# Kernel tuning notes

Hardware: AMD Instinct MI355X
Metric: run time of the kernel (lower is better)

The kernel has to match this reference:

```python
import jax, jax.numpy as jnp
from jax import lax
import numpy as np


D_MODEL = 1024
BATCH = 8
SEQ = 4096
DEPTH = 4

GRID_W = 64
CTX_LEN = 256
MIXER_KINDS = ('rwkv7', 'rglru', 'natten')
RMS_EPS = 1e-6

RW_HEAD_DIM = 64
RW_HEADS = D_MODEL // RW_HEAD_DIM
RW_LORA = 64
RW_GN_EPS = 64e-5

LRU_WIDTH = 1408
LRU_BLOCKS = 16
LRU_BLOCK_DIM = LRU_WIDTH // LRU_BLOCKS
LRU_CONV = 4
LRU_C = 8.0

NA_HEAD_DIM = 64
NA_HEADS = D_MODEL // NA_HEAD_DIM
NA_WIDTH = NA_HEADS * NA_HEAD_DIM
WIN_H = 8
WIN_W = 16
ROPE_THETA = 10000.0


def rms_norm(x, g, eps=RMS_EPS):
    xf = x.astype(jnp.float32)
    xf = xf * lax.rsqrt(jnp.mean(xf * xf, axis=-1, keepdims=True) + eps)
    return xf.astype(x.dtype) * g


def centred_shift(h):
    prev = jnp.pad(h[:, :-1], ((0, 0), (1, 0), (0, 0)))
    nxt = jnp.pad(h[:, 1:], ((0, 0), (0, 1), (0, 0)))
    return 0.5 * (prev + nxt)


def rwkv7_project(h, p):
    B, T, D = h.shape
    heads = lambda t: t.reshape(B, T, RW_HEADS, RW_HEAD_DIM)
    xx = centred_shift(h) - h
    mu = p['mu']
    xr, xw, xk, xv, xa, xg = [h + xx * mu[j] for j in range(6)]
    w_in = p['w_in']
    r = heads(xr @ w_in[0])
    k = heads(xk @ w_in[1])
    v = heads(xv @ w_in[2])
    gate = jax.nn.silu(xg @ w_in[3])
    k_k = p['k_ka'][0].reshape(RW_HEADS, RW_HEAD_DIM)
    k_a = p['k_ka'][1].reshape(RW_HEADS, RW_HEAD_DIM)
    kkf = (k * k_k).astype(jnp.float32)
    kk = (kkf / jnp.maximum(jnp.sqrt(jnp.sum(kkf * kkf, -1, keepdims=True)), 1e-12)).astype(k.dtype)
    b0, down, up = p['lora_b0'], p['lora_down'], p['lora_up']
    decay, a, k_dir = [], [], []
    for d in range(2):
        w_log = -jax.nn.softplus(-(b0[d, 0] + jnp.tanh(xw @ down[d, 0]) @ up[d, 0])) - 0.5
        a_d = heads(jax.nn.sigmoid(b0[d, 1] + (xa @ down[d, 1]) @ up[d, 1]))
        decay.append(heads(jnp.exp(-jnp.exp(w_log))))
        a.append(a_d)
        k_dir.append(k * (1.0 + (a_d - 1.0) * k_a))
    return dict(r=r, v=v, kk=kk, decay=decay, a=a, k=k_dir, gate=gate)


def rwkv7_scan(proj, d, s0, reverse):
    def step(S, inp):
        r_t, w_t, k_t, kk_t, a_t, v_t = inp
        sa = jnp.einsum('bhvk,bhk->bhv', S, -kk_t)
        S = (S * w_t[:, :, None, :] + sa[..., None] * (kk_t * a_t)[:, :, None, :]
             + v_t[..., None] * k_t[:, :, None, :])
        return S, jnp.einsum('bhvk,bhk->bhv', S, r_t)
    xs = tuple(jnp.moveaxis(t, 1, 0) for t in
               (proj['r'], proj['decay'][d], proj['k'][d], proj['kk'], proj['a'][d], proj['v']))
    s_final, ys = lax.scan(step, s0, xs, reverse=reverse)
    return jnp.moveaxis(ys, 0, 1), s_final


def rwkv7_output(proj, y, p):
    B, T, H, Dh = y.shape
    yf = y.astype(jnp.float32)
    mean = jnp.mean(yf, -1, keepdims=True)
    var = jnp.mean(jnp.square(yf - mean), -1, keepdims=True)
    yn = ((yf - mean) * lax.rsqrt(var + RW_GN_EPS)).astype(y.dtype).reshape(B, T, H * Dh)
    yn = yn * p['gn'][0] + p['gn'][1]
    r, v, r_k = proj['r'], proj['v'], p['r_k']
    bonus = (jnp.sum(r * proj['k'][0] * r_k, -1, keepdims=True)
             + jnp.sum(r * proj['k'][1] * r_k, -1, keepdims=True)) * v
    return ((yn + bonus.reshape(B, T, H * Dh)) * proj['gate']) @ p['w_out']


def rwkv7_mixer(h_l, h_c, p, ctx_out):
    proj_c = rwkv7_project(h_c, p)
    proj_l = rwkv7_project(h_l, p)
    s0 = jnp.zeros((h_l.shape[0], RW_HEADS, RW_HEAD_DIM, RW_HEAD_DIM), h_l.dtype)
    ys_c, ys_l = [], []
    for d in range(2):
        rev = d == 1
        y_c, s_c = rwkv7_scan(proj_c, d, s0, rev)
        y_l, _ = rwkv7_scan(proj_l, d, s_c, rev)
        ys_c.append(y_c)
        ys_l.append(y_l)
    out_l = rwkv7_output(proj_l, ys_l[0] + ys_l[1], p)
    out_c = rwkv7_output(proj_c, ys_c[0] + ys_c[1], p) if ctx_out else None
    return out_l, out_c


def depthwise_conv_centred(x, w, b):
    T = x.shape[1]
    xp = jnp.pad(x, ((0, 0), (LRU_CONV // 2, LRU_CONV - 1 - LRU_CONV // 2), (0, 0)))
    out = b + xp[:, 0:T] * w[0]
    for j in range(1, LRU_CONV):
        out = out + xp[:, j:j + T] * w[j]
    return out


def block_diag(x, w, b):
    B, T, _ = x.shape
    xb = x.reshape(B, T, LRU_BLOCKS, LRU_BLOCK_DIM)
    return jnp.einsum('btnc,ncd->btnd', xb, w).reshape(B, T, LRU_WIDTH) + b


def rglru_coeffs(x, p, d):
    r = jax.nn.sigmoid(block_diag(x, p['gate_w'][d, 0], p['gate_b'][d, 0]))
    i = jax.nn.sigmoid(block_diag(x, p['gate_w'][d, 1], p['gate_b'][d, 1]))
    log_a = -LRU_C * r * jax.nn.softplus(-p['lam'][d])
    a = jnp.exp(log_a)
    b = jnp.sqrt(-jnp.expm1(2.0 * log_a)) * (i * x)
    return a, b


def linear_scan(a, b, h0, reverse):
    def combine(e1, e2):
        a1, b1 = e1
        a2, b2 = e2
        return a1 * a2, a2 * b1 + b2
    a_cum, b_cum = lax.associative_scan(combine, (a, b), axis=1, reverse=reverse)
    h = a_cum * h0[:, None, :] + b_cum
    final = h[:, 0] if reverse else h[:, -1]
    return h, final


def rglru_mixer(h_l, h_c, p, ctx_out):
    def pre(h):
        z = h @ p['w_in']
        xr, g = z[..., :LRU_WIDTH], z[..., LRU_WIDTH:]
        return depthwise_conv_centred(xr, p['conv_w'], p['conv_b']), jax.nn.silu(g)
    x_c, g_c = pre(h_c)
    x_l, g_l = pre(h_l)
    h0 = jnp.zeros((h_l.shape[0], LRU_WIDTH), h_l.dtype)
    hs_c, hs_l = [], []
    for d in range(2):
        rev = d == 1
        a, b = rglru_coeffs(x_c, p, d)
        hc, hc_final = linear_scan(a, b, h0, rev)
        a, b = rglru_coeffs(x_l, p, d)
        hl, _ = linear_scan(a, b, hc_final, rev)
        hs_c.append(hc)
        hs_l.append(hl)
    out_l = ((hs_l[0] + hs_l[1]) * g_l) @ p['w_out']
    out_c = ((hs_c[0] + hs_c[1]) * g_c) @ p['w_out'] if ctx_out else None
    return out_l, out_c


def axial_rope(x, row, col):
    half = x.shape[-1] // 2
    nfreq = half // 2
    inv = ROPE_THETA ** (-jnp.arange(nfreq, dtype=jnp.float32) / nfreq)
    def rot(xp, pos):
        ang = pos.astype(jnp.float32)[:, None] * inv
        cos = jnp.cos(ang)[None, :, None, :]
        sin = jnp.sin(ang)[None, :, None, :]
        x1, x2 = xp[..., :nfreq], xp[..., nfreq:]
        return jnp.concatenate([x1 * cos - x2 * sin, x1 * sin + x2 * cos], -1).astype(x.dtype)
    return jnp.concatenate([rot(x[..., :half], row), rot(x[..., half:], col)], -1)


def natten_mixer(h_l, h_c, p, ctx_out):
    B, T, _ = h_l.shape
    rows = T // GRID_W
    kh = min(WIN_H, rows)
    H, Dh = NA_HEADS, NA_HEAD_DIM
    scale = Dh ** -0.5

    def project(h):
        n = h.shape[1]
        q, k, v, g = jnp.split(h @ p['w_in'], 4, axis=-1)
        q = rms_norm(q.reshape(B, n, H, Dh), p['qk_g'][0])
        k = rms_norm(k.reshape(B, n, H, Dh), p['qk_g'][1])
        return q, k, v.reshape(B, n, H, Dh), jax.nn.silu(g)

    q_c, k_c, v_c, g_c = project(h_c)
    q_l, k_l, v_l, g_l = project(h_l)
    pos = jnp.arange(T)
    row, col = pos // GRID_W, pos % GRID_W
    q_rot = axial_rope(q_l, row, col)
    k_rot = axial_rope(k_l, row, col)
    to_rows = lambda t: jnp.moveaxis(t.reshape(B, rows, GRID_W, H, Dh), 1, 0)
    k_grid = k_rot.reshape(B, rows, GRID_W, H, Dh)
    v_grid = v_l.reshape(B, rows, GRID_W, H, Dh)

    cols = np.arange(GRID_W)
    c_start = np.clip(cols - WIN_W // 2, 0, GRID_W - WIN_W)
    col_ok = (cols[None, :] >= c_start[:, None]) & (cols[None, :] < c_start[:, None] + WIN_W)
    col_ok = jnp.asarray(col_ok)[:, None, :]
    dc_idx = np.clip(cols[None, :] - cols[:, None] + WIN_W - 1, 0, 2 * WIN_W - 2)
    n_band = kh * GRID_W

    def row_block(args):
        r, q_r, q_p = args
        start = jnp.clip(r - kh // 2, 0, rows - kh)
        k_band = lax.dynamic_slice_in_dim(k_grid, start, kh, axis=1)
        v_band = lax.dynamic_slice_in_dim(v_grid, start, kh, axis=1)
        s_band = jnp.einsum('bqhd,bikhd->bhqik', q_r, k_band).astype(jnp.float32) * scale
        dr_idx = start + jnp.arange(kh) - r + WIN_H - 1
        bias = p['rpb'][:, dr_idx[None, :, None], dc_idx[:, None, :]]
        s_band = jnp.where(col_ok, s_band + bias.astype(jnp.float32), -jnp.inf)
        s_band = s_band.reshape(B, H, GRID_W, n_band)
        s_ctx = jnp.einsum('bqhd,bchd->bhqc', q_p, k_c).astype(jnp.float32) * scale
        prob = jax.nn.softmax(jnp.concatenate([s_band, s_ctx], -1), axis=-1).astype(v_l.dtype)
        o = jnp.einsum('bhqj,bjhd->bqhd', prob[..., :n_band], v_band.reshape(B, n_band, H, Dh))
        return o + jnp.einsum('bhqc,bchd->bqhd', prob[..., n_band:], v_c)

    o = lax.map(row_block, (jnp.arange(rows), to_rows(q_rot), to_rows(q_l)))
    o = jnp.moveaxis(o, 0, 1).reshape(B, T, NA_WIDTH)
    out_l = (o * g_l) @ p['w_out']
    out_c = None
    if ctx_out:
        s = jnp.einsum('bqhd,bkhd->bhqk', q_c, k_c).astype(jnp.float32) * scale
        prob = jax.nn.softmax(s, axis=-1).astype(v_c.dtype)
        o_c = jnp.einsum('bhqk,bkhd->bqhd', prob, v_c).reshape(B, h_c.shape[1], NA_WIDTH)
        out_c = (o_c * g_c) @ p['w_out']
    return out_l, out_c


MIXERS = {'rwkv7': rwkv7_mixer, 'rglru': rglru_mixer, 'natten': natten_mixer}


def layer_forward(x, ctx, c_act, cctx_act, p, kind, ctx_out):
    mod_l = c_act @ p['ada_w'] + p['ada_b']
    mod_c = cctx_act @ p['ada_w'] + p['ada_b']
    shift_l, scale_l, gate_l = jnp.split(mod_l[:, None, :], 3, axis=-1)
    shift_c, scale_c, gate_c = jnp.split(mod_c, 3, axis=-1)
    h_l = rms_norm(x, p['norm_g']) * (1.0 + scale_l) + shift_l
    h_c = rms_norm(ctx, p['norm_g']) * (1.0 + scale_c) + shift_c
    y_l, y_c = MIXERS[kind](h_l, h_c, p, ctx_out)
    x = x + gate_l * y_l
    if ctx_out:
        ctx = ctx + gate_c * y_c
    return x, ctx


def _normal(key, shape, scale):
    return scale * jax.random.normal(key, shape, jnp.float32)


def _ada_params(ks, pre):
    return {
        pre + 'norm_g': 1.0 + _normal(ks[0], (D_MODEL,), 0.02),
# ... rest of the reference not shown
```

## Files before the change

kernel.hip:

```cpp
#include <hip/hip_runtime.h>
#include <hip/hip_cooperative_groups.h>
#include <cstdio>
#include <cstdint>
namespace cg = cooperative_groups;

#ifndef N_LAUNCH_MODE
#define N_LAUNCH_MODE 1
#endif

typedef unsigned short bf16_t;
typedef short bf16x8 __attribute__((ext_vector_type(8)));
typedef float f32x4 __attribute__((ext_vector_type(4)));
typedef float f32x16 __attribute__((ext_vector_type(16)));
typedef float f32x2 __attribute__((ext_vector_type(2)));
typedef unsigned u32x4 __attribute__((ext_vector_type(4)));
typedef unsigned u32x2 __attribute__((ext_vector_type(2)));

#define DEVI __device__ __forceinline__

constexpr int D = 1024, NB = 8, SEQ = 4096, CTX = 256;
constexpr int ML = NB * SEQ;
constexpr int MC = NB * CTX;
constexpr int MT = ML + MC;
constexpr int LW = 1408;
// ... 21 lines not shown
constexpr size_t OFF_W2OUT = OFF_W2IN + (size_t)4096 * 1024 * 2;
constexpr size_t OFF_XC = OFF_W2OUT + SZ_SQ;
constexpr size_t OFF_BON = OFF_XC + (size_t)MC * 1024 * 4;
constexpr size_t OFF_BIG = OFF_BON + (size_t)2 * MT * 16 * 4;
constexpr size_t OFF_HB = OFF_BIG;
constexpr size_t OFF_A0 = OFF_BIG + SZ_ACT;
constexpr size_t OFF_A1 = OFF_A0 + SZ_ACT;
constexpr size_t OFF_A2 = OFF_A1 + SZ_ACT;
constexpr size_t OFF_A3 = OFF_A2 + SZ_ACT;
constexpr size_t OFF_A4 = OFF_A3 + SZ_ACT;
constexpr size_t OFF_WD = OFF_A4 + SZ_ACT;
constexpr size_t OFF_AD = OFF_WD + (size_t)MT * 128 * 2;
constexpr size_t WS_END = OFF_AD + (size_t)MT * 128 * 2;
constexpr size_t SZ_LRU = (size_t)MT * LW * 2;
constexpr size_t OFF_HS0 = OFF_BIG;
constexpr size_t OFF_XR = OFF_BIG + SZ_LRU;
constexpr size_t OFF_GG = OFF_XR + SZ_LRU;
constexpr size_t OFF_HS1 = OFF_GG + SZ_LRU;
static_assert(OFF_HS1 + SZ_LRU <= WS_END, "lru overlay");
static_assert(WS_END <= (size_t)536870912, "ws");

struct Params {
  const float* in[45];
  float* out;
  char* ws;
  int ph_lo, ph_hi;
};

DEVI u32x4 mk4(unsigned a, unsigned b, unsigned c, unsigned d) { u32x4 r = {a, b, c, d}; return r; }
DEVI int opaque_tid() { int t = threadIdx.x; asm volatile("" : "+v"(t)); return t; }
DEVI float bf_lo(unsigned u) { return __uint_as_float(u << 16); }
DEVI float bf_hi(unsigned u) { return __uint_as_float(u & 0xffff0000u); }
DEVI float bf2f(bf16_t h) { return __uint_as_float(((unsigned)h) << 16); }
DEVI unsigned pk_bf16(float lo, float hi) { unsigned r; asm("v_cvt_pk_bf16_f32 %0, %1, %2" : "=v"(r) : "v"(lo), "v"(hi)); return r; }
DEVI bf16_t f2bf(float f) { return (bf16_t)(pk_bf16(f, 0.f) & 0xffffu); }
DEVI float wave_sum(float v) {
#pragma unroll
  for (int o = 32; o; o >>= 1) v += __shfl_xor(v, o);
  return v;
}
DEVI float sigmoidf_(float x) { return __builtin_amdgcn_rcpf(1.f + __expf(-x)); }
DEVI float siluf_(float x) { return x * __builtin_amdgcn_rcpf(1.f + __expf(-x)); }
DEVI float softplusf_(float x) { return fmaxf(x, 0.f) + __logf(1.f + __expf(-fabsf(x))); }
DEVI f32x16 mfma32(u32x4 a, u32x4 b, f32x16 c) {
  return __builtin_amdgcn_mfma_f32_32x32x16_bf16(__builtin_bit_cast(bf16x8, a), __builtin_bit_cast(bf16x8, b), c, 0, 0, 0);
}
DEVI f32x4 mfma16(u32x4 a, u32x4 b, f32x4 c) {
  return __builtin_amdgcn_mfma_f32_16x16x32_bf16(__builtin_bit_cast(bf16x8, a), __builtin_bit_cast(bf16x8, b), c, 0, 0, 0);
}
template <int CTRL> DEVI float dpp_f(float v) {
  return __int_as_float(__builtin_amdgcn_update_dpp(0, __float_as_int(v), CTRL, 0xf, 0xf, true));
}
DEVI float sum8(float v) {
  v += dpp_f<0xB1>(v);
  v += dpp_f<0x4E>(v);
  v += dpp_f<0x141>(v);
  return v;
}

#define XB_TMO      128
#define XB_XCNT(j)  (256  + 64 * (j))
#define XB_XSUB(j)  (1280 + 64 * (j))
#define XB_XGEN(j)  (2304 + 64 * (j))
#define XB_TOP      3328
#define XB_TOPGEN   3392
#define XCD_BAR_WORDS 3456
#define XB_SPIN_CAP (1u << 18)
// ... 224 lines not shown
struct ALPlain {
  const bf16_t* A; int lda;
  typedef u32x4 Regs;
  DEVI void stage(float*, int) const {}
  DEVI void issue(Regs& r, int row, int k) const { r = *(const u32x4*)(A + (size_t)row * lda + k); }
  DEVI u32x4 finish(const Regs& r, const float*, int) const { return r; }
};
struct ALMix {
  const bf16_t* H; const bf16_t* HS; const float* mu;
  struct Regs { u32x4 h, s; };
  DEVI void stage(float* sMu, int n0) const {
    const int grp = n0 >> 10;
    const int j = grp == 0 ? 0 : grp == 1 ? 2 : grp == 2 ? 3 : grp == 3 ? 5 : (n0 - 4096) < 128 ? 1 : 4;
    for (int e = threadIdx.x; e < 1024; e += NTHR) sMu[e] = mu[j * 1024 + e];
  }
  DEVI void issue(Regs& r, int row, int k) const {
    r.h = *(const u32x4*)(H + (size_t)row * 1024 + k);
    r.s = *(const u32x4*)(HS + (size_t)row * 1024 + k);
  }
  DEVI unsigned mix2(unsigned h, unsigned s, float m0, float m1) const {
    const float h0 = bf_lo(h), h1 = bf_hi(h), s0 = bf_lo(s), s1 = bf_hi(s);
    return pk_bf16(h0 + (s0 - h0) * m0, h1 + (s1 - h1) * m1);
  }
  DEVI u32x4 finish(const Regs& r, const float* sMu, int k) const {
    const float4 ma = *(const float4*)(sMu + k), mb = *(const float4*)(sMu + k + 4);
    u32x4 o;
    o.x = mix2(r.h.x, r.s.x, ma.x, ma.y); o.y = mix2(r.h.y, r.s.y, ma.z, ma.w);
    o.z = mix2(r.h.z, r.s.z, mb.x, mb.y); o.w = mix2(r.h.w, r.s.w, mb.z, mb.w);
    return o;
  }
};

template <class AL, class EP>
__device__ __forceinline__ void gemm_phase(char* lds, const bf16_t* __restrict__ Bt, int K, int mtiles, int ntiles, const AL al, const EP ep, int n_base = 0, bool reverse = false) {
  bf16_t* sA = (bf16_t*)lds;
  bf16_t* sB = (bf16_t*)(lds + 73728);
  float* sMu = (float*)(lds + 110592);
  const int tid = opaque_tid(), lane = tid & 63, wv = tid >> 6, wm = wv >> 1, wn = wv & 1;
  const int l31 = lane & 31, lh = lane >> 5;
  const int nk = K >> 6;
  const int ldrow = tid >> 3, ldk = (tid & 7) * 8;
  const int total = mtiles * ntiles;
  const int bid = reverse ? (int)(gridDim.x - 1 - blockIdx.x) : (int)blockIdx.x;
  const int nslots = gridDim.x >> 3, xcd = bid & 7, slot = bid >> 3;
  const int gm = 4 * ntiles;
  for (int chunk = xcd; chunk * nslots < total; chunk += 8) {
    const int tile = chunk * nslots + slot;
    if (tile >= total) break;
    const int grp = tile / gm, rem = tile - grp * gm;
    const int mt = grp * 4 + (rem & 3), nt = rem >> 2;
    const int m0 = mt * 256, n0 = n_base + nt * 128;
    __syncthreads();
    al.stage(sMu, n0);
    f32x16 acc[2][2];
#pragma unroll
    for (int a = 0; a < 2; ++a)
#pragma unroll
      for (int b = 0; b < 2; ++b)
#pragma unroll
        for (int r = 0; r < 16; ++r) acc[a][b][r] = 0.f;
    typename AL::Regs ar[4];
    u32x4 br[2];
#pragma unroll
    for (int i = 0; i < 4; ++i) al.issue(ar[i], m0 + ldrow + 64 * i, ldk);
#pragma unroll
    for (int i = 0; i < 2; ++i) br[i] = *(const u32x4*)(Bt + (size_t)(n0 + ldrow + 64 * i) * K + ldk);
    __syncthreads();
#pragma unroll
    for (int i = 0; i < 4; ++i) *(u32x4*)(sA + (ldrow + 64 * i) * 72 + ldk) = al.finish(ar[i], sMu, ldk);
#pragma unroll
    for (int i = 0; i < 2; ++i) *(u32x4*)(sB + (ldrow + 64 * i) * 72 + ldk) = br[i];
    __syncthreads();
    for (int kt = 0; kt < nk; ++kt) {
      const int cur = kt & 1;
      const bool more = (kt + 1) < nk;
      const int k0n = (kt + 1) * 64 + ldk;
      if (more) {
#pragma unroll
        for (int i = 0; i < 4; ++i) al.issue(ar[i], m0 + ldrow + 64 * i, k0n);
#pragma unroll
        for (int i = 0; i < 2; ++i) br[i] = *(const u32x4*)(Bt + (size_t)(n0 + ldrow + 64 * i) * K + k0n);
      }
      __builtin_amdgcn_sched_barrier(0);
      const bf16_t* a_ = sA + cur * (256 * 72);
// ... 81 lines not shown
      const int k0n = (kt + 1) * 64 + ldk;
      if (more) {
#pragma unroll
        for (int i = 0; i < 4; ++i) al.issue(ar[i], m0 + ldrow + 64 * i, k0n);
#pragma unroll
        for (int i = 0; i < 4; ++i) br[i] = *(const u32x4*)(Bt + (size_t)(n0 + ldrow + 64 * i) * K + k0n);
      }
      __builtin_amdgcn_sched_barrier(0);
      const bf16_t* a_ = sA + cur * (256 * 72);
      const bf16_t* b_ = sB + cur * (256 * 72);
#pragma unroll
      for (int kk = 0; kk < 4; ++kk) {
        u32x4 af[2];
#pragma unroll
        for (int mi = 0; mi < 2; ++mi) af[mi] = *(const u32x4*)(a_ + (wm * 64 + mi * 32 + l31) * 72 + kk * 16 + lh * 8);
#pragma unroll
        for (int ni = 0; ni < 4; ++ni) {
          const u32x4 bfr = *(const u32x4*)(b_ + (wn * 128 + ni * 32 + l31) * 72 + kk * 16 + lh * 8);
#pragma unroll
          for (int mi = 0; mi < 2; ++mi) acc[mi][ni] = mfma32(bfr, af[mi], acc[mi][ni]);
        }
      }
      __builtin_amdgcn_sched_barrier(0);
      if (more) {
        bf16_t* an = sA + (cur ^ 1) * (256 * 72);
        bf16_t* bn = sB + (cur ^ 1) * (256 * 72);
#pragma unroll
        for (int i = 0; i < 4; ++i) *(u32x4*)(an + (ldrow + 64 * i) * 72 + ldk) = al.finish(ar[i], sMu, k0n);
#pragma unroll
        for (int i = 0; i < 4; ++i) *(u32x4*)(bn + (ldrow + 64 * i) * 72 + ldk) = br[i];
      }
      __syncthreads();
    }
#pragma unroll
    for (int mi = 0; mi < 2; ++mi)
#pragma unroll
      for (int ni = 0; ni < 4; ++ni) {
#pragma unroll
        for (int q = 0; q < 4; ++q) {
          const int row = m0 + wm * 64 + mi * 32 + l31;
          const int col = n0 + wn * 128 + ni * 32 + 8 * q + 4 * lh;
          f32x4 v = {acc[mi][ni][4 * q], acc[mi][ni][4 * q + 1], acc[mi][ni][4 * q + 2], acc[mi][ni][4 * q + 3]};
          ep(row, col, v);
        }
        __builtin_amdgcn_sched_barrier(0);
      }
  }
}

DEVI void st_bf16x4(bf16_t* p, f32x4 v) { u32x2 o; o.x = pk_bf16(v[0], v[1]); o.y = pk_bf16(v[2], v[3]); *(u32x2*)p = o; }

struct EpRwkvIn {
  bf16_t *R, *K, *V, *G, *WD, *AD;
  DEVI void operator()(int row, int col, f32x4 v) const {
    const int grp = col >> 10;
    if (grp < 4) {
      const int c = col & 1023;
      bf16_t* dst = grp == 0 ? R : grp == 1 ? K : grp == 2 ? V : G;
      if (grp == 3) { v[0] = siluf_(v[0]); v[1] = siluf_(v[1]); v[2] = siluf_(v[2]); v[3] = siluf_(v[3]); }
      st_bf16x4(dst + (size_t)row * 1024 + c, v);
    } else {
      const int c = col - 4096;
      if (c < 128) {
#pragma unroll
        for (int i = 0; i < 4; ++i) { const float t = __expf(2.f * v[i]); v[i] = 1.f - 2.f / (t + 1.f); }
        st_bf16x4(WD + (size_t)row * 128 + c, v);
      } else st_bf16x4(AD + (size_t)row * 128 + (c - 128), v);
    }
  }
};
struct EpRes {
  const float* xl_src; const float* xc_src; float* xl_dst; float* xc_dst; const float* modL;
  DEVI void operator()(int row, int col, f32x4 v) const {
    const bool lat = row < ML;
    const size_t off = lat ? (size_t)row * 1024 + col : (size_t)(row - ML) * 1024 + col;
    const float* src = (lat ? xl_src : xc_src) + off;
    float* dst = (lat ? xl_dst : xc_dst) + off;
    const f32x4 g = *(const f32x4*)(modL + (lat ? (row >> 12) : 8) * 3072 + 2048 + col);
    f32x4 x = *(const f32x4*)src;
    x += g * v;
    *(f32x4*)dst = x;
  }
};
struct EpLruIn {
  bf16_t *XR, *GG;
  DEVI void operator()(int row, int col, f32x4 v) const {
    if (col < LW) st_bf16x4(XR + (size_t)row * LW + col, v);
    else { v[0] = siluf_(v[0]); v[1] = siluf_(v[1]); v[2] = siluf_(v[2]); v[3] = siluf_(v[3]); st_bf16x4(GG + (size_t)row * LW + (col - LW), v); }
  }
};
struct EpNatIn {
  bf16_t *Q, *K, *VT, *G;
  DEVI void operator()(int row, int col, f32x4 v) const {
    const int grp = col >> 10, c = col & 1023;
    if (grp == 0) st_bf16x4(Q + (size_t)row * 1024 + c, v);
    else if (grp == 1) st_bf16x4(K + (size_t)row * 1024 + c, v);
    else if (grp == 3) { v[0] = siluf_(v[0]); v[1] = siluf_(v[1]); v[2] = siluf_(v[2]); v[3] = siluf_(v[3]); st_bf16x4(G + (size_t)row * 1024 + c, v); }
    else {
      unsigned idx, T;
      if (row < ML) { const unsigned b = row >> 12, t = row & 4095; T = 4096u; idx = ((b * 1024u + (unsigned)c) << 12) + t; }
      else { const unsigned r2 = row - ML; const unsigned b = r2 >> 8, t = r2 & 255; T = 256u; idx = (unsigned)ML * 1024u + ((b * 1024u + (unsigned)c) << 8) + t; }
#pragma unroll
      for (int i = 0; i < 4; ++i) VT[idx + (unsigned)i * T] = f2bf(v[i]);
    }
  }
};

constexpr int SSTR = 388;
DEVI int rwkv_row(int b, int d, int s) {
  if (s < 256) return ML + b * 256 + (d ? 255 - s : s);
  const int t = s - 256;
  return b * 4096 + (d ? 4095 - t : t);
}

struct ScanRec { f32x4 n0, n1, r0, r1, w0, w1, k0, k1, d0, d1; f32x2 vv, cc; };
DEVI void scan_load(ScanRec& R, const float* rec, int sp, int row0) {
  R.n0 = *(const f32x4*)(rec + 8 * sp);        R.n1 = *(const f32x4*)(rec + 8 * sp + 4);
  R.r0 = *(const f32x4*)(rec + 64 + 8 * sp);   R.r1 = *(const f32x4*)(rec + 64 + 8 * sp + 4);
  R.w0 = *(const f32x4*)(rec + 128 + 8 * sp);  R.w1 = *(const f32x4*)(rec + 128 + 8 * sp + 4);
  R.k0 = *(const f32x4*)(rec + 192 + 8 * sp);  R.k1 = *(const f32x4*)(rec + 192 + 8 * sp + 4);
  R.d0 = *(const f32x4*)(rec + 256 + 8 * sp);  R.d1 = *(const f32x4*)(rec + 256 + 8 * sp + 4);
  R.vv = *(const f32x2*)(rec + 320 + row0);
  R.cc = *(const f32x2*)(rec + 384);
}
DEVI f32x2 lo2(f32x4 v) { return (f32x2){v[0], v[1]}; }
DEVI f32x2 hi2(f32x4 v) { return (f32x2){v[2], v[3]}; }
DEVI float dot8(const f32x2 (&S)[4], f32x4 a, f32x4 b) {
  f32x2 acc = S[0] * lo2(a);
  acc = S[1] * hi2(a) + acc;
  acc = S[2] * lo2(b) + acc;
  acc = S[3] * hi2(b) + acc;
  return acc[0] + acc[1];
}
DEVI void upd8(f32x2 (&S)[4], const ScanRec& R, float sa, float v) {
  const f32x2 sa2 = {sa, sa}, v2 = {v, v};
  S[0] = S[0] * lo2(R.w0) + (sa2 * lo2(R.k0) + v2 * lo2(R.d0));
  S[1] = S[1] * hi2(R.w0) + (sa2 * hi2(R.k0) + v2 * hi2(R.d0));
  S[2] = S[2] * lo2(R.w1) + (sa2 * lo2(R.k1) + v2 * lo2(R.d1));
  S[3] = S[3] * hi2(R.w1) + (sa2 * hi2(R.k1) + v2 * hi2(R.d1));
}
DEVI void scan_step(f32x2 (&SA)[4], f32x2 (&SB)[4], const ScanRec& R, float* yout, bool wr) {
  float saA = dot8(SA, R.n0, R.n1), yA = dot8(SA, R.r0, R.r1);
  float saB = dot8(SB, R.n0, R.n1), yB = dot8(SB, R.r0, R.r1);
  saA = sum8(saA); saB = sum8(saB); yA = sum8(yA); yB = sum8(yB);
  upd8(SA, R, saA, R.vv[0]);
  upd8(SB, R, saB, R.vv[1]);
  if (wr) *(f32x2*)yout = (f32x2){yA + saA * R.cc[0] + R.vv[0] * R.cc[1], yB + saB * R.cc[0] + R.vv[1] * R.cc[1]};
}
DEVI float sum16(float v) { v = sum8(v); v += dpp_f<0x140>(v); return v; }

__device__ __forceinline__ void rwkv_scan_phase(char* lds, const bf16_t* __restrict__ R, const bf16_t* __restrict__ Kb, const bf16_t* __restrict__ V,
                                const bf16_t* __restrict__ WD, const bf16_t* __restrict__ AD, const bf16_t* __restrict__ Wup,
                                const float* __restrict__ b0, const float* __restrict__ k_ka, const float* __restrict__ r_k,
                                bf16_t* __restrict__ Y0, bf16_t* __restrict__ Y1, float* __restrict__ BON) {
  float* stepbuf = (float*)lds;
  float* wbuf = stepbuf + 2 * 16 * SSTR;
  float* abuf = wbuf + 1024;
  float* ybuf = abuf + 1024;
  const int tid = opaque_tid(), lane = tid & 63, wv = tid >> 6;
  constexpr int NCH = (256 + 4096) / 16;
  for (int chain = blockIdx.x; chain < 256; chain += gridDim.x) {
    const int d = chain & 1, h = (chain >> 1) & 15, b = chain >> 5;
    __syncthreads();
    if (wv < 4) {
      const int sp = lane & 7, row0 = wv * 16 + (lane >> 3) * 2;
      const bool wr = sp == 0;
      f32x2 SA[4], SB[4];
#pragma unroll
      for (int j = 0; j < 4; ++j) { SA[j] = (f32x2){0.f, 0.f}; SB[j] = (f32x2){0.f, 0.f}; }
      __syncthreads();
      __syncthreads();
      for (int c = 0; c < NCH; ++c) {
        const float* sb = stepbuf + (c & 1) * 16 * SSTR;
        float* yb = ybuf + (c & 1) * 1024 + row0;
        ScanRec ra, rb;
        scan_load(ra, sb, sp, row0);
#pragma unroll
        for (int i = 0; i < 8; i += 2) {
          scan_load(rb, sb + (i + 1) * SSTR, sp, row0);
          scan_step(SA, SB, ra, yb + i * 64, wr);
          scan_load(ra, sb + (i + 2) * SSTR, sp, row0);
          scan_step(SA, SB, rb, yb + (i + 1) * 64, wr);
        }
        __syncthreads();
#pragma unroll
        for (int i = 8; i < 16; i += 2) {
          scan_load(rb, sb + (i + 1) * SSTR, sp, row0);
          scan_step(SA, SB, ra, yb + i * 64, wr);
          if (i + 2 < 16) scan_load(ra, sb + (i + 2) * SSTR, sp, row0);
          scan_step(SA, SB, rb, yb + (i + 1) * 64, wr);
        }
        __syncthreads();
      }
    } else {
      const int ptid = tid - 256, pw = wv - 4;
      bf16_t* Y = d ? Y1 : Y0;
      const int ncol = h * 64 + pw * 16 + (lane & 15);
      u32x4 bu[2][2];
      float bias_u[2];
#pragma unroll
      for (int kind = 0; kind < 2; ++kind) {
        const bf16_t* wu = Wup + ((size_t)(d * 2 + kind) * 1024 + ncol) * 64 + 8 * (lane >> 4);
        bu[kind][0] = *(const u32x4*)wu; bu[kind][1] = *(const u32x4*)(wu + 32);
        bias_u[kind] = b0[(d * 2 + kind) * 1024 + ncol];
      }
      const int ti = ptid >> 4, dq = ptid & 15;
      const int hc = h * 64 + 4 * dq;
      const f32x4 kkv = *(const f32x4*)(k_ka + hc), kav = *(const f32x4*)(k_ka + 1024 + hc), rkv = *(const f32x4*)(r_k + hc);
      u32x4 xw0, xw1, xa0, xa1; u32x2 rr, kr, vr;
      auto issue = [&](int c) {
        const int rowA = rwkv_row(b, d, c * 16 + (lane & 15));
        const bf16_t* xp = WD + (size_t)rowA * 128 + d * 64 + 8 * (lane >> 4);
        const bf16_t* xq = AD + (size_t)rowA * 128 + d * 64 + 8 * (lane >> 4);
        xw0 = *(const u32x4*)xp; xw1 = *(const u32x4*)(xp + 32);
        xa0 = *(const u32x4*)xq; xa1 = *(const u32x4*)(xq + 32);
        const int rowB = rwkv_row(b, d, c * 16 + ti);
        rr = *(const u32x2*)(R + (size_t)rowB * 1024 + hc);
        kr = *(const u32x2*)(Kb + (size_t)rowB * 1024 + hc);
        vr = *(const u32x2*)(V + (size_t)rowB * 1024 + hc);
      };
      auto stepA = [&]() {
        f32x4 accw = {0.f, 0.f, 0.f, 0.f}, acca = {0.f, 0.f, 0.f, 0.f};
        accw = mfma16(xw0, bu[0][0], accw); accw = mfma16(xw1, bu[0][1], accw);
        acca = mfma16(xa0, bu[1][0], acca); acca = mfma16(xa1, bu[1][1], acca);
#pragma unroll
        for (int r = 0; r < 4; ++r) {
          const int o = ((lane >> 4) * 4 + r) * 64 + pw * 16 + (lane & 15);
          const float wl = -softplusf_(-(accw[r] + bias_u[0])) - 0.5f;
          wbuf[o] = __expf(-__expf(wl));
          abuf[o] = sigmoidf_(acca[r] + bias_u[1]);
        }
      };
      auto stepB = [&](int c, float* sb) {
        const float rv[4] = {bf_lo(rr.x), bf_hi(rr.x), bf_lo(rr.y), bf_hi(rr.y)};
        const float kv[4] = {bf_lo(kr.x), bf_hi(kr.x), bf_lo(kr.y), bf_hi(kr.y)};
        const float vv[4] = {bf_lo(vr.x), bf_hi(vr.x), bf_lo(vr.y), bf_hi(vr.y)};
        const f32x4 av = *(const f32x4*)(abuf + ti * 64 + 4 * dq), wv4 = *(const f32x4*)(wbuf + ti * 64 + 4 * dq);
        float q[4], ss = 0.f;
#pragma unroll
        for (int i = 0; i < 4; ++i) { q[i] = kv[i] * kkv[i]; ss += q[i] * q[i]; }
        ss = sum16(ss);
        const float inv = __builtin_amdgcn_rsqf(fmaxf(ss, 1e-24f));
        f32x4 nk, wrr, ka, kd, vo;
        float c1 = 0.f, c2 = 0.f, bn = 0.f;
#pragma unroll
        for (int i = 0; i < 4; ++i) {
          const float n = q[i] * inv;
          kd[i] = kv[i] * (1.f + (av[i] - 1.f) * kav[i]);
          ka[i] = n * av[i];
          nk[i] = -n; wrr[i] = wv4[i] * rv[i]; vo[i] = vv[i];
          c1 += ka[i] * rv[i]; c2 += kd[i] * rv[i]; bn += rv[i] * kd[i] * rkv[i];
        }
        c1 = sum16(c1); c2 = sum16(c2); bn = sum16(bn);
        float* rec = sb + ti * SSTR;
        *(f32x4*)(rec + 4 * dq) = nk;
        *(f32x4*)(rec + 64 + 4 * dq) = wrr;
        *(f32x4*)(rec + 128 + 4 * dq) = wv4;
        *(f32x4*)(rec + 192 + 4 * dq) = ka;
        *(f32x4*)(rec + 256 + 4 * dq) = kd;
        *(f32x4*)(rec + 320 + 4 * dq) = vo;
        if (dq == 0) {
          *(f32x2*)(rec + 384) = (f32x2){c1, c2};
          BON[((size_t)d * MT + rwkv_row(b, d, c * 16 + ti)) * 16 + h] = bn;
        }
      };
      auto storeY = [&](int c) {
        const f32x4 yv = *(const f32x4*)(ybuf + (c & 1) * 1024 + ti * 64 + 4 * dq);
        u32x2 o; o.x = pk_bf16(yv[0], yv[1]); o.y = pk_bf16(yv[2], yv[3]);
        *(u32x2*)(Y + (size_t)rwkv_row(b, d, c * 16 + ti) * 1024 + hc) = o;
      };
      issue(0);
      stepA();
      __syncthreads();
      stepB(0, stepbuf);
      issue(1);
      __syncthreads();
      for (int c = 0; c < NCH; ++c) {
        const bool more = (c + 1) < NCH;
        if (more) stepA();
        if (c >= 1) storeY(c - 1);
        __syncthreads();
        if (more) {
          stepB(c + 1, stepbuf + ((c + 1) & 1) * 16 * SSTR);
          if (c + 2 < NCH) issue(c + 2);
        }
        __builtin_amdgcn_sched_barrier(0);
        __syncthreads();
        __builtin_amdgcn_sched_barrier(0);
      }
      storeY(NCH - 1);
    }
  }
}

__device__ __forceinline__ void rwkv_post_phase(const bf16_t* __restrict__ Y0, const bf16_t* __restrict__ Y1, const bf16_t* __restrict__ V,
// ... 390 lines not shown
          u32x2 o;
          o.x = pk_bf16(st.O[qt][dt][4 * q4] * inv * bf_lo(gv.x), st.O[qt][dt][4 * q4 + 1] * inv * bf_hi(gv.x));
          o.y = pk_bf16(st.O[qt][dt][4 * q4 + 2] * inv * bf_lo(gv.y), st.O[qt][dt][4 * q4 + 3] * inv * bf_hi(gv.y));
          *(u32x2*)zp = o;
        }
    }
  }
}

template <int ph>
__device__ __forceinline__ void run_phase(const Params& p, char* lds, bool last_rep) {
  char* ws = p.ws;
  const float* MOD = (const float*)(ws + OFF_MOD);
  float* XC = (float*)(ws + OFF_XC);
  bf16_t* HB = (bf16_t*)(ws + OFF_HB);
  bf16_t* A0 = (bf16_t*)(ws + OFF_A0); bf16_t* A1 = (bf16_t*)(ws + OFF_A1); bf16_t* A2 = (bf16_t*)(ws + OFF_A2);
  bf16_t* A3 = (bf16_t*)(ws + OFF_A3); bf16_t* A4 = (bf16_t*)(ws + OFF_A4);
  bf16_t* WD = (bf16_t*)(ws + OFF_WD); bf16_t* AD = (bf16_t*)(ws + OFF_AD);
  float* BON = (float*)(ws + OFF_BON);
  if (ph == 0) { phase0(p, lds); return; }
  constexpr int layer = (ph - 1) / 5, sub = (ph - 1) % 5;
  const float* modL = MOD + (size_t)layer * 9 * 3072;
  const float* xl_cur = layer == 0 ? p.in[0] : p.out;
  const float* xc_cur = layer == 0 ? p.in[2] : XC;
  if (layer == 0 || layer == 3) {
    const int ib = layer ? 33 : 4;
    const bf16_t* WIN = (const bf16_t*)(ws + (layer ? OFF_W3IN : OFF_W0IN));
    const bf16_t* WUP = (const bf16_t*)(ws + (layer ? OFF_W3UP : OFF_W0UP));
    const bf16_t* WOUT = (const bf16_t*)(ws + (layer ? OFF_W3OUT : OFF_W0OUT));
    if (sub == 0) norm_phase<true>(xl_cur, xc_cur, p.in[ib], modL, HB, A4);
    else if (sub == 1) { ALMix al{HB, A4, p.in[ib + 4]}; EpRwkvIn ep{A0, A1, A2, A3, WD, AD}; gemm256_phase(lds, WIN, 1024, MT / 256, 16, al, ep); gemm_phase(lds, WIN, 1024, MT / 256, 2, al, ep, 4096, true); }
    else if (sub == 2) rwkv_scan_phase(lds, A0, A1, A2, WD, AD, WUP, p.in[ib + 5], p.in[ib + 8], p.in[ib + 9], HB, A4, BON);
    else if (sub == 3) rwkv_post_phase(HB, A4, A2, A3, BON, p.in[ib + 10], layer == 3 ? ML : MT);
    else { ALPlain al{A3, 1024}; EpRes ep{xl_cur, xc_cur, p.out, XC, modL}; gemm256_phase(lds, WOUT, 1024, (layer == 3 ? ML : MT) / 256, 4, al, ep); }
  } else if (layer == 1) {
    bf16_t* HS0 = (bf16_t*)(ws + OFF_HS0); bf16_t* XR = (bf16_t*)(ws + OFF_XR); bf16_t* GG = (bf16_t*)(ws + OFF_GG); bf16_t* HS1 = (bf16_t*)(ws + OFF_HS1);
    if (sub == 0) norm_phase<false>(xl_cur, xc_cur, p.in[16], modL, HB, nullptr);
    else if (sub == 1) { ALPlain al{HB, 1024}; EpLruIn ep{XR, GG}; gemm256_phase(lds, (const bf16_t*)(ws + OFF_W1IN), 1024, MT / 256, 11, al, ep); }
    else if (sub == 2) rglru_phase(lds, XR, (const bf16_t*)(ws + OFF_W1G), p.in[20], p.in[21], p.in[23], p.in[24], HS0, HS1);
    else if (sub == 3) lru_z_phase(HS0, HS1, GG);
    else { ALPlain al{GG, LW}; EpRes ep{xl_cur, xc_cur, p.out, XC, modL}; gemm256_phase(lds, (const bf16_t*)(ws + OFF_W1OUT), LW, MT / 256, 4, al, ep); }
  } else {
    if (sub == 0) norm_phase<false>(xl_cur, xc_cur, p.in[26], modL, HB, nullptr);
    else if (sub == 1) { ALPlain al{HB, 1024}; EpNatIn ep{A0, A1, A2, A3}; gemm256_phase(lds, (const bf16_t*)(ws + OFF_W2IN), 1024, MT / 256, 16, al, ep); }
    else if (sub == 2) nat_qk_phase(A0, A1, A4, p.in[30]);
    else if (sub == 3) natten_phase(lds, A0, A4, A1, A2, A3, p.in[31], last_rep ? A3 : HB);
    else { ALPlain al{A3, 1024}; EpRes ep{xl_cur, xc_cur, p.out, XC, modL}; gemm256_phase(lds, (const bf16_t*)(ws + OFF_W2OUT), 1024, MT / 256, 4, al, ep); }
  }
}

__global__ void __launch_bounds__(NTHR) mega_kernel(Params p) {
  __shared__ __attribute__((aligned(16))) char lds[LDS_BYTES];
  __shared__ u32x4 xb_words;
  cg::grid_group grid = cg::this_grid();
  if (threadIdx.x == 0) xb_words = (u32x4){0u, 0u, 0u, 0u};
  __syncthreads();
  const XcdBarrier xb = xcd_barrier_post((unsigned*)(p.ws + OFF_BAR), (volatile LAS unsigned*)&xb_words);
#define PHASE(k) if (p.ph_lo <= k && k < p.ph_hi) { for (int rep = 0; rep < REP[k]; ++rep) { run_phase<k>(p, lds, rep + 1 == REP[k]); if (rep + 1 < REP[k] || k + 1 < p.ph_hi) { if (k == 0) grid.sync(); else xcd_barrier(xb); } } }
  PHASE(0) PHASE(1) PHASE(2) PHASE(3) PHASE(4) PHASE(5) PHASE(6) PHASE(7) PHASE(8) PHASE(9) PHASE(10)
  PHASE(11) PHASE(12) PHASE(13) PHASE(14) PHASE(15) PHASE(16) PHASE(17) PHASE(18) PHASE(19) PHASE(20)
#undef PHASE
}

extern "C" void kernel_launch(void* const* d_in, const int* in_sizes, int n_in, void* d_out, int out_size, void* d_ws, size_t ws_size,
                              hipStream_t stream) {
  static int grid_blocks = 0;
  if (!grid_blocks) {
    int dev = 0, cus = 0, per_cu = 0;
    hipGetDevice(&dev);
    hipDeviceGetAttribute(&cus, hipDeviceAttributeMultiprocessorCount, dev);
    hipOccupancyMaxActiveBlocksPerMultiprocessor(&per_cu, mega_kernel, NTHR, 0);
    if (per_cu < 1) { fprintf(stderr, "occupancy query returned %d\n", per_cu); per_cu = 1; }
    if (per_cu > 1) per_cu = 1;
    grid_blocks = cus * per_cu;
    if (n_in != 45 || ws_size < WS_END) fprintf(stderr, "unexpected n_in %d / ws %zu (need %zu)\n", n_in, ws_size, (size_t)WS_END);
  }
  Params p{};
  for (int i = 0; i < 45; ++i) p.in[i] = (const float*)d_in[i];
  p.out = (float*)d_out;
  p.ws = (char*)d_ws;
// ... 14 lines not shown
```

Measured before the change: 6.484 ms.

## Use MFMA for RWKV scan dot products, stage residual epilogue through LDS, split ctx GEMM

The RWKV7 scan step now computes the state-vector dot products (sa and y) with two 16x16x32 bf16 MFMAs on a bf16-packed state, replacing per-lane fp32 dot8 plus cross-lane reductions. The step-record layout is repacked to match, with nk and r stored as bf16. The residual-output GEMM epilogue now goes through LDS so each lane writes contiguous rows. The context rows of the output projection run as a separate smaller-tile GEMM so the context work is spread more evenly. pk_bf16 now uses a compiler convert instead of inline asm. Rounding the scan state to bf16 for the dot products lowers precision.

```diff
diff --git a/kernel.hip b/kernel.hip
--- a/kernel.hip
+++ b/kernel.hip
@@ -77,7 +77,8 @@
 DEVI float bf_lo(unsigned u) { return __uint_as_float(u << 16); }
 DEVI float bf_hi(unsigned u) { return __uint_as_float(u & 0xffff0000u); }
 DEVI float bf2f(bf16_t h) { return __uint_as_float(((unsigned)h) << 16); }
-DEVI unsigned pk_bf16(float lo, float hi) { unsigned r; asm("v_cvt_pk_bf16_f32 %0, %1, %2" : "=v"(r) : "v"(lo), "v"(hi)); return r; }
+typedef __bf16 bf16x2_t __attribute__((ext_vector_type(2)));
+DEVI unsigned pk_bf16(float lo, float hi) { f32x2 f = {lo, hi}; bf16x2_t v = __builtin_convertvector(f, bf16x2_t); return __builtin_bit_cast(unsigned, v); }
 DEVI bf16_t f2bf(float f) { return (bf16_t)(pk_bf16(f, 0.f) & 0xffffu); }
 DEVI float wave_sum(float v) {
 #pragma unroll
@@ -368,7 +369,7 @@
 };
 
 template <class AL, class EP>
-__device__ __forceinline__ void gemm_phase(char* lds, const bf16_t* __restrict__ Bt, int K, int mtiles, int ntiles, const AL al, const EP ep, int n_base = 0, bool reverse = false) {
+__device__ __forceinline__ void gemm_phase(char* lds, const bf16_t* __restrict__ Bt, int K, int mtiles, int ntiles, const AL al, const EP ep, int n_base = 0, bool reverse = false, int mt_base = 0) {
   bf16_t* sA = (bf16_t*)lds;
   bf16_t* sB = (bf16_t*)(lds + 73728);
   float* sMu = (float*)(lds + 110592);
@@ -385,7 +386,7 @@
     if (tile >= total) break;
     const int grp = tile / gm, rem = tile - grp * gm;
     const int mt = grp * 4 + (rem & 3), nt = rem >> 2;
-    const int m0 = mt * 256, n0 = n_base + nt * 128;
+    const int m0 = (mt_base + mt) * 256, n0 = n_base + nt * 128;
     __syncthreads();
     al.stage(sMu, n0);
     f32x16 acc[2][2];
@@ -533,6 +534,25 @@
       }
       __syncthreads();
     }
+    if constexpr (EP::VIA_LDS) {
+      float* reg = (float*)(lds + wv * 16896);
+#pragma unroll
+      for (int mi = 0; mi < 2; ++mi) {
+#pragma unroll
+        for (int ni = 0; ni < 4; ++ni)
+#pragma unroll
+          for (int q = 0; q < 4; ++q) {
+            f32x4 v = {acc[mi][ni][4 * q], acc[mi][ni][4 * q + 1], acc[mi][ni][4 * q + 2], acc[mi][ni][4 * q + 3]};
+            *(f32x4*)(reg + l31 * 132 + ni * 32 + 8 * q + 4 * lh) = v;
+          }
+#pragma unroll 4
+        for (int it = 0; it < 16; ++it) {
+          const int rl = it * 2 + lh;
+          const f32x4 v = *(const f32x4*)(reg + rl * 132 + l31 * 4);
+          ep(m0 + wm * 64 + mi * 32 + rl, n0 + wn * 128 + l31 * 4, v);
+        }
+      }
+    } else
 #pragma unroll
     for (int mi = 0; mi < 2; ++mi)
 #pragma unroll
@@ -552,6 +572,7 @@
 DEVI void st_bf16x4(bf16_t* p, f32x4 v) { u32x2 o; o.x = pk_bf16(v[0], v[1]); o.y = pk_bf16(v[2], v[3]); *(u32x2*)p = o; }
 
 struct EpRwkvIn {
+  static constexpr bool VIA_LDS = false;
   bf16_t *R, *K, *V, *G, *WD, *AD;
   DEVI void operator()(int row, int col, f32x4 v) const {
     const int grp = col >> 10;
@@ -571,6 +592,7 @@
   }
 };
 struct EpRes {
+  static constexpr bool VIA_LDS = true;
   const float* xl_src; const float* xc_src; float* xl_dst; float* xc_dst; const float* modL;
   DEVI void operator()(int row, int col, f32x4 v) const {
     const bool lat = row < ML;
@@ -584,6 +606,7 @@
   }
 };
 struct EpLruIn {
+  static constexpr bool VIA_LDS = false;
   bf16_t *XR, *GG;
   DEVI void operator()(int row, int col, f32x4 v) const {
     if (col < LW) st_bf16x4(XR + (size_t)row * LW + col, v);
@@ -591,6 +614,7 @@
   }
 };
 struct EpNatIn {
+  static constexpr bool VIA_LDS = false;
   bf16_t *Q, *K, *VT, *G;
   DEVI void operator()(int row, int col, f32x4 v) const {
     const int grp = col >> 10, c = col & 1023;
@@ -607,46 +631,43 @@
   }
 };
 
-constexpr int SSTR = 388;
+constexpr int SSTR = 356;
 DEVI int rwkv_row(int b, int d, int s) {
   if (s < 256) return ML + b * 256 + (d ? 255 - s : s);
   const int t = s - 256;
   return b * 4096 + (d ? 4095 - t : t);
 }
 
-struct ScanRec { f32x4 n0, n1, r0, r1, w0, w1, k0, k1, d0, d1; f32x2 vv, cc; };
-DEVI void scan_load(ScanRec& R, const float* rec, int sp, int row0) {
-  R.n0 = *(const f32x4*)(rec + 8 * sp);        R.n1 = *(const f32x4*)(rec + 8 * sp + 4);
-  R.r0 = *(const f32x4*)(rec + 64 + 8 * sp);   R.r1 = *(const f32x4*)(rec + 64 + 8 * sp + 4);
-  R.w0 = *(const f32x4*)(rec + 128 + 8 * sp);  R.w1 = *(const f32x4*)(rec + 128 + 8 * sp + 4);
-  R.k0 = *(const f32x4*)(rec + 192 + 8 * sp);  R.k1 = *(const f32x4*)(rec + 192 + 8 * sp + 4);
-  R.d0 = *(const f32x4*)(rec + 256 + 8 * sp);  R.d1 = *(const f32x4*)(rec + 256 + 8 * sp + 4);
-  R.vv = *(const f32x2*)(rec + 320 + row0);
-  R.cc = *(const f32x2*)(rec + 384);
+constexpr int SREC_BF = 260;
+struct ScanRec { f32x4 w[4], k[4], d[4]; u32x4 a1, a2; float vv; f32x2 cc; };
+DEVI void scan_load(ScanRec& R, const float* rec, int kq, int role_off, int srow) {
+#pragma unroll
+  for (int hf = 0; hf < 2; ++hf) {
+    R.w[hf * 2] = *(const f32x4*)(rec + hf * 32 + 8 * kq);        R.w[hf * 2 + 1] = *(const f32x4*)(rec + hf * 32 + 8 * kq + 4);
+    R.k[hf * 2] = *(const f32x4*)(rec + 64 + hf * 32 + 8 * kq);   R.k[hf * 2 + 1] = *(const f32x4*)(rec + 64 + hf * 32 + 8 * kq + 4);
+    R.d[hf * 2] = *(const f32x4*)(rec + 128 + hf * 32 + 8 * kq);  R.d[hf * 2 + 1] = *(const f32x4*)(rec + 128 + hf * 32 + 8 * kq + 4);
+  }
+  const char* ab = (const char*)(rec + SREC_BF) + role_off + kq * 16;
+  R.a1 = *(const u32x4*)ab; R.a2 = *(const u32x4*)(ab + 64);
+  R.vv = rec[192 + srow];
+  R.cc = *(const f32x2*)(rec + 256);
 }
 DEVI f32x2 lo2(f32x4 v) { return (f32x2){v[0], v[1]}; }
 DEVI f32x2 hi2(f32x4 v) { return (f32x2){v[2], v[3]}; }
-DEVI float dot8(const f32x2 (&S)[4], f32x4 a, f32x4 b) {
-  f32x2 acc = S[0] * lo2(a);
-  acc = S[1] * hi2(a) + acc;
-  acc = S[2] * lo2(b) + acc;
-  acc = S[3] * hi2(b) + acc;
-  return acc[0] + acc[1];
-}
-DEVI void upd8(f32x2 (&S)[4], const ScanRec& R, float sa, float v) {
+DEVI void scan_step(f32x2 (&S)[8], const ScanRec& R, float* yout, bool wr) {
+  const u32x4 b1 = mk4(pk_bf16(S[0][0], S[0][1]), pk_bf16(S[1][0], S[1][1]), pk_bf16(S[2][0], S[2][1]), pk_bf16(S[3][0], S[3][1]));
+  const u32x4 b2 = mk4(pk_bf16(S[4][0], S[4][1]), pk_bf16(S[5][0], S[5][1]), pk_bf16(S[6][0], S[6][1]), pk_bf16(S[7][0], S[7][1]));
+  f32x4 D = {0.f, 0.f, 0.f, 0.f};
+  D = mfma16(R.a1, b1, D);
+  D = mfma16(R.a2, b2, D);
+  const float sa = D[0], y0 = D[1], v = R.vv;
   const f32x2 sa2 = {sa, sa}, v2 = {v, v};
-  S[0] = S[0] * lo2(R.w0) + (sa2 * lo2(R.k0) + v2 * lo2(R.d0));
-  S[1] = S[1] * hi2(R.w0) + (sa2 * hi2(R.k0) + v2 * hi2(R.d0));
-  S[2] = S[2] * lo2(R.w1) + (sa2 * lo2(R.k1) + v2 * lo2(R.d1));
-  S[3] = S[3] * hi2(R.w1) + (sa2 * hi2(R.k1) + v2 * hi2(R.d1));
-}
-DEVI void scan_step(f32x2 (&SA)[4], f32x2 (&SB)[4], const ScanRec& R, float* yout, bool wr) {
-  float saA = dot8(SA, R.n0, R.n1), yA = dot8(SA, R.r0, R.r1);
-  float saB = dot8(SB, R.n0, R.n1), yB = dot8(SB, R.r0, R.r1);
-  saA = sum8(saA); saB = sum8(saB); yA = sum8(yA); yB = sum8(yB);
-  upd8(SA, R, saA, R.vv[0]);
-  upd8(SB, R, saB, R.vv[1]);
-  if (wr) *(f32x2*)yout = (f32x2){yA + saA * R.cc[0] + R.vv[0] * R.cc[1], yB + saB * R.cc[0] + R.vv[1] * R.cc[1]};
+#pragma unroll
+  for (int q = 0; q < 4; ++q) {
+    S[2 * q] = S[2 * q] * lo2(R.w[q]) + (sa2 * lo2(R.k[q]) + v2 * lo2(R.d[q]));
+    S[2 * q + 1] = S[2 * q + 1] * hi2(R.w[q]) + (sa2 * hi2(R.k[q]) + v2 * hi2(R.d[q]));
+  }
+  if (wr) *yout = y0 + sa * R.cc[0] + v * R.cc[1];
 }
 DEVI float sum16(float v) { v = sum8(v); v += dpp_f<0x140>(v); return v; }
 
@@ -664,32 +685,33 @@
     const int d = chain & 1, h = (chain >> 1) & 15, b = chain >> 5;
     __syncthreads();
     if (wv < 4) {
-      const int sp = lane & 7, row0 = wv * 16 + (lane >> 3) * 2;
-      const bool wr = sp == 0;
-      f32x2 SA[4], SB[4];
-#pragma unroll
-      for (int j = 0; j < 4; ++j) { SA[j] = (f32x2){0.f, 0.f}; SB[j] = (f32x2){0.f, 0.f}; }
+      const int kq = lane >> 4, srow = wv * 16 + (lane & 15);
+      const int role = lane & 3, role_off = (role < 2 ? role : 2) * 128;
+      const bool wr = kq == 0;
+      f32x2 S[8];
+#pragma unroll
+      for (int j = 0; j < 8; ++j) S[j] = (f32x2){0.f, 0.f};
       __syncthreads();
       __syncthreads();
       for (int c = 0; c < NCH; ++c) {
         const float* sb = stepbuf + (c & 1) * 16 * SSTR;
-        float* yb = ybuf + (c & 1) * 1024 + row0;
+        float* yb = ybuf + (c & 1) * 1024 + srow;
         ScanRec ra, rb;
-        scan_load(ra, sb, sp, row0);
+        scan_load(ra, sb, kq, role_off, srow);
 #pragma unroll
         for (int i = 0; i < 8; i += 2) {
-          scan_load(rb, sb + (i + 1) * SSTR, sp, row0);
-          scan_step(SA, SB, ra, yb + i * 64, wr);
-          scan_load(ra, sb + (i + 2) * SSTR, sp, row0);
-          scan_step(SA, SB, rb, yb + (i + 1) * 64, wr);
+          scan_load(rb, sb + (i + 1) * SSTR, kq, role_off, srow);
+          scan_step(S, ra, yb + i * 64, wr);
+          scan_load(ra, sb + (i + 2) * SSTR, kq, role_off, srow);
+          scan_step(S, rb, yb + (i + 1) * 64, wr);
         }
         __syncthreads();
 #pragma unroll
         for (int i = 8; i < 16; i += 2) {
-          scan_load(rb, sb + (i + 1) * SSTR, sp, row0);
-          scan_step(SA, SB, ra, yb + i * 64, wr);
-          if (i + 2 < 16) scan_load(ra, sb + (i + 2) * SSTR, sp, row0);
-          scan_step(SA, SB, rb, yb + (i + 1) * 64, wr);
+          scan_load(rb, sb + (i + 1) * SSTR, kq, role_off, srow);
+          scan_step(S, ra, yb + i * 64, wr);
+          if (i + 2 < 16) scan_load(ra, sb + (i + 2) * SSTR, kq, role_off, srow);
+          scan_step(S, rb, yb + (i + 1) * 64, wr);
         }
         __syncthreads();
       }
@@ -754,14 +776,20 @@
         }
         c1 = sum16(c1); c2 = sum16(c2); bn = sum16(bn);
         float* rec = sb + ti * SSTR;
-        *(f32x4*)(rec + 4 * dq) = nk;
-        *(f32x4*)(rec + 64 + 4 * dq) = wrr;
-        *(f32x4*)(rec + 128 + 4 * dq) = wv4;
-        *(f32x4*)(rec + 192 + 4 * dq) = ka;
-        *(f32x4*)(rec + 256 + 4 * dq) = kd;
-        *(f32x4*)(rec + 320 + 4 * dq) = vo;
+        *(f32x4*)(rec + 4 * dq) = wv4;
+        *(f32x4*)(rec + 64 + 4 * dq) = ka;
+        *(f32x4*)(rec + 128 + 4 * dq) = kd;
+        *(f32x4*)(rec + 192 + 4 * dq) = vo;
+        {
+          bf16_t* bb = (bf16_t*)(rec + SREC_BF);
+          u32x2 t0; t0.x = pk_bf16(nk[0], nk[1]); t0.y = pk_bf16(nk[2], nk[3]);
+          u32x2 t1; t1.x = pk_bf16(wrr[0], wrr[1]); t1.y = pk_bf16(wrr[2], wrr[3]);
+          *(u32x2*)(bb + 4 * dq) = t0;
+          *(u32x2*)(bb + 64 + 4 * dq) = t1;
+          *(u32x2*)(bb + 128 + 4 * dq) = (u32x2){0u, 0u};
+        }
         if (dq == 0) {
-          *(f32x2*)(rec + 384) = (f32x2){c1, c2};
+          *(f32x2*)(rec + 256) = (f32x2){c1, c2};
           BON[((size_t)d * MT + rwkv_row(b, d, c * 16 + ti)) * 16 + h] = bn;
         }
       };
@@ -1218,20 +1246,20 @@
     else if (sub == 1) { ALMix al{HB, A4, p.in[ib + 4]}; EpRwkvIn ep{A0, A1, A2, A3, WD, AD}; gemm256_phase(lds, WIN, 1024, MT / 256, 16, al, ep); gemm_phase(lds, WIN, 1024, MT / 256, 2, al, ep, 4096, true); }
     else if (sub == 2) rwkv_scan_phase(lds, A0, A1, A2, WD, AD, WUP, p.in[ib + 5], p.in[ib + 8], p.in[ib + 9], HB, A4, BON);
     else if (sub == 3) rwkv_post_phase(HB, A4, A2, A3, BON, p.in[ib + 10], layer == 3 ? ML : MT);
-    else { ALPlain al{A3, 1024}; EpRes ep{xl_cur, xc_cur, p.out, XC, modL}; gemm256_phase(lds, WOUT, 1024, (layer == 3 ? ML : MT) / 256, 4, al, ep); }
+    else { ALPlain al{A3, 1024}; EpRes ep{xl_cur, xc_cur, p.out, XC, modL}; gemm256_phase(lds, WOUT, 1024, ML / 256, 4, al, ep); if (layer != 3) gemm_phase(lds, WOUT, 1024, MC / 256, 8, al, ep, 0, false, ML / 256); }
   } else if (layer == 1) {
     bf16_t* HS0 = (bf16_t*)(ws + OFF_HS0); bf16_t* XR = (bf16_t*)(ws + OFF_XR); bf16_t* GG = (bf16_t*)(ws + OFF_GG); bf16_t* HS1 = (bf16_t*)(ws + OFF_HS1);
     if (sub == 0) norm_phase<false>(xl_cur, xc_cur, p.in[16], modL, HB, nullptr);
     else if (sub == 1) { ALPlain al{HB, 1024}; EpLruIn ep{XR, GG}; gemm256_phase(lds, (const bf16_t*)(ws + OFF_W1IN), 1024, MT / 256, 11, al, ep); }
     else if (sub == 2) rglru_phase(lds, XR, (const bf16_t*)(ws + OFF_W1G), p.in[20], p.in[21], p.in[23], p.in[24], HS0, HS1);
     else if (sub == 3) lru_z_phase(HS0, HS1, GG);
-    else { ALPlain al{GG, LW}; EpRes ep{xl_cur, xc_cur, p.out, XC, modL}; gemm256_phase(lds, (const bf16_t*)(ws + OFF_W1OUT), LW, MT / 256, 4, al, ep); }
+    else { ALPlain al{GG, LW}; EpRes ep{xl_cur, xc_cur, p.out, XC, modL}; gemm256_phase(lds, (const bf16_t*)(ws + OFF_W1OUT), LW, ML / 256, 4, al, ep); gemm_phase(lds, (const bf16_t*)(ws + OFF_W1OUT), LW, MC / 256, 8, al, ep, 0, false, ML / 256); }
   } else {
     if (sub == 0) norm_phase<false>(xl_cur, xc_cur, p.in[26], modL, HB, nullptr);
     else if (sub == 1) { ALPlain al{HB, 1024}; EpNatIn ep{A0, A1, A2, A3}; gemm256_phase(lds, (const bf16_t*)(ws + OFF_W2IN), 1024, MT / 256, 16, al, ep); }
     else if (sub == 2) nat_qk_phase(A0, A1, A4, p.in[30]);
     else if (sub == 3) natten_phase(lds, A0, A4, A1, A2, A3, p.in[31], last_rep ? A3 : HB);
-    else { ALPlain al{A3, 1024}; EpRes ep{xl_cur, xc_cur, p.out, XC, modL}; gemm256_phase(lds, (const bf16_t*)(ws + OFF_W2OUT), 1024, MT / 256, 4, al, ep); }
+    else { ALPlain al{A3, 1024}; EpRes ep{xl_cur, xc_cur, p.out, XC, modL}; gemm256_phase(lds, (const bf16_t*)(ws + OFF_W2OUT), 1024, ML / 256, 4, al, ep); gemm_phase(lds, (const bf16_t*)(ws + OFF_W2OUT), 1024, MC / 256, 8, al, ep, 0, false, ML / 256); }
   }
 }
 
```

New measurement: 6.243 ms. 1.04x faster.
